# Performance work log

Measured on AMD Instinct MI355X. Metric: run time of the kernel, lower is better.

## Reference

```python
"""Hybrid decoder layer: parallel head groups of multi-head latent attention (MLA,
DeepSeek-V3 style, decoupled rotary key) and forgetting attention (FoX), both
widened Mamba-block style with a SiLU gate path, one combined input projection,
one output projection, sandwich RMSNorm around the single mixer sub-layer.

Inputs:
  x          (BATCH, SEQ, D_MODEL) float32   residual stream
  positions  (BATCH, SEQ) int32              token positions (rotary in MLA heads)
  per-layer parameters stacked on a leading DEPTH axis.
Output:
  (BATCH, SEQ, D_MODEL)
"""
import jax, jax.numpy as jnp
from jax import lax
import numpy as np

D_MODEL = 2048
BATCH = 4
SEQ = 4096
DEPTH = 1

Q_BLOCK = 128
HEAD_WIDTH = 128
MLA_HEADS = (D_MODEL // 2) // HEAD_WIDTH
MLA_NOPE_DIM = 128
MLA_ROPE_DIM = 64
MLA_V_DIM = 128
MLA_QK_DIM = MLA_NOPE_DIM + MLA_ROPE_DIM
MLA_Q_RANK = 768
MLA_KV_RANK = 512
MLA_WIDTH = MLA_HEADS * MLA_V_DIM
FOX_HEADS = (D_MODEL // 2) // HEAD_WIDTH
FOX_HEAD_DIM = HEAD_WIDTH
FOX_WIDTH = FOX_HEADS * FOX_HEAD_DIM
D_MIX = MLA_WIDTH + FOX_WIDTH
ROPE_THETA = 10000.0
NORM_EPS = 1e-6
IN_SPLITS = (MLA_Q_RANK, MLA_KV_RANK, MLA_ROPE_DIM, MLA_WIDTH,
             FOX_WIDTH, FOX_WIDTH, FOX_WIDTH, FOX_HEADS, FOX_WIDTH)
D_IN = (MLA_Q_RANK + MLA_KV_RANK + MLA_ROPE_DIM + MLA_WIDTH
        + 4 * FOX_WIDTH + FOX_HEADS)


def _rms_norm(x, g):
    xf = x.astype(jnp.float32)
    y = xf * lax.rsqrt(jnp.mean(xf * xf, axis=-1, keepdims=True) + NORM_EPS)
    return (y * g.astype(jnp.float32)).astype(x.dtype)


def _rope_angles(positions, dim):
    inv_freq = ROPE_THETA ** (-jnp.arange(0, dim, 2, dtype=jnp.float32) / dim)
    ang = positions.astype(jnp.float32)[..., None] * inv_freq
    return jnp.cos(ang), jnp.sin(ang)


def _apply_rope(x, cos, sin):
    xf = x.astype(jnp.float32)
    half = xf.shape[-1] // 2
    x1, x2 = xf[..., :half], xf[..., half:]
    out = jnp.concatenate([x1 * cos - x2 * sin, x2 * cos + x1 * sin], axis=-1)
    return out.astype(x.dtype)


def _causal_block_sweep(score_fn, v):
    """Causal softmax attention over 128-query blocks.
    score_fn(start) -> float32 logits (B, H, Q_BLOCK, S); v: (B, S, H, dv).
    Returns (B, S, H*dv)."""
    b, seq = v.shape[0], v.shape[1]
    n_blocks = seq // Q_BLOCK
    key_pos = jnp.arange(seq)

    def one_block(i):
        start = i * Q_BLOCK
        logits = score_fn(start)
        q_pos = start + jnp.arange(Q_BLOCK)
        logits = jnp.where(key_pos[None, :] <= q_pos[:, None], logits, -jnp.inf)
        p = jax.nn.softmax(logits, axis=-1).astype(v.dtype)
        return jnp.einsum('bhqs,bshd->bqhd', p, v)

    out = lax.map(one_block, jnp.arange(n_blocks))
    return out.transpose(1, 0, 2, 3, 4).reshape(b, seq, -1)


def _mla_branch(q_lat, kv_lat, k_rope_raw, g_q, w_uq, g_kv, w_ukv, cos, sin):
    b, s, _ = q_lat.shape
    q = (_rms_norm(q_lat, g_q) @ w_uq).reshape(b, s, MLA_HEADS, MLA_QK_DIM)
    q_nope = q[..., :MLA_NOPE_DIM]
    q_rope = _apply_rope(q[..., MLA_NOPE_DIM:], cos[:, :, None, :], sin[:, :, None, :])
    kv = (_rms_norm(kv_lat, g_kv) @ w_ukv).reshape(b, s, MLA_HEADS, MLA_NOPE_DIM + MLA_V_DIM)
    k_nope, v = kv[..., :MLA_NOPE_DIM], kv[..., MLA_NOPE_DIM:]
    k_rope = _apply_rope(k_rope_raw, cos, sin)
    scale = MLA_QK_DIM ** -0.5

    def score(start):
        qn = lax.dynamic_slice_in_dim(q_nope, start, Q_BLOCK, axis=1)
        qr = lax.dynamic_slice_in_dim(q_rope, start, Q_BLOCK, axis=1)
        s_nope = jnp.einsum('bqhd,bshd->bhqs', qn, k_nope, preferred_element_type=jnp.float32)
        s_rope = jnp.einsum('bqhr,bsr->bhqs', qr, k_rope, preferred_element_type=jnp.float32)
        return (s_nope + s_rope) * scale

    return _causal_block_sweep(score, v)


def _fox_branch(q, k, v, f_logit, b_forget):
    b, s, _ = q.shape
    q = q.reshape(b, s, FOX_HEADS, FOX_HEAD_DIM)
    k = k.reshape(b, s, FOX_HEADS, FOX_HEAD_DIM)
    v = v.reshape(b, s, FOX_HEADS, FOX_HEAD_DIM)
    log_f = jax.nn.log_sigmoid(f_logit.astype(jnp.float32) + b_forget.astype(jnp.float32))
    c = jnp.cumsum(log_f, axis=1).transpose(0, 2, 1)
    scale = FOX_HEAD_DIM ** -0.5

    def score(start):
        qb = lax.dynamic_slice_in_dim(q, start, Q_BLOCK, axis=1)
        cq = lax.dynamic_slice_in_dim(c, start, Q_BLOCK, axis=2)
        logits = jnp.einsum('bqhd,bshd->bhqs', qb, k, preferred_element_type=jnp.float32) * scale
        return logits + cq[:, :, :, None] - c[:, :, None, :]

    return _causal_block_sweep(score, v)


def _hybrid_layer(x, cos, sin, g_pre, w_in, g_q, w_uq, g_kv, w_ukv, b_forget, w_out, g_post):
    h = _rms_norm(x, g_pre)
    proj = h @ w_in
    split_points = np.cumsum(IN_SPLITS)[:-1].tolist()
    (q_lat, kv_lat, k_rope_raw, gate_mla,
     fq, fk, fv, f_logit, gate_fox) = jnp.split(proj, split_points, axis=-1)
    o_mla = _mla_branch(q_lat, kv_lat, k_rope_raw, g_q, w_uq, g_kv, w_ukv, cos, sin) * jax.nn.silu(gate_mla)
    o_fox = _fox_branch(fq, fk, fv, f_logit, b_forget) * jax.nn.silu(gate_fox)
    o = jnp.concatenate([o_mla, o_fox], axis=-1) @ w_out
    return x + _rms_norm(o, g_post)


def setup_inputs(seed: int = 0) -> dict:
    key = jax.random.key(seed)
    ks = jax.random.split(key, 12)
    f32 = jnp.float32
    x = jax.random.normal(ks[0], (BATCH, SEQ, D_MODEL), f32)
    offsets = jax.random.randint(ks[1], (BATCH, 1), 0, 1024, dtype=jnp.int32)
    positions = jnp.arange(SEQ, dtype=jnp.int32)[None, :] + offsets
    g_pre = 1.0 + 0.02 * jax.random.normal(ks[2], (DEPTH, D_MODEL), f32)
    w_in = jax.random.normal(ks[3], (DEPTH, D_MODEL, D_IN), f32) * D_MODEL ** -0.5
    g_q_latent = 1.0 + 0.02 * jax.random.normal(ks[4], (DEPTH, MLA_Q_RANK), f32)
    w_uq = jax.random.normal(ks[5], (DEPTH, MLA_Q_RANK, MLA_HEADS * MLA_QK_DIM), f32) * MLA_Q_RANK ** -0.5
    g_kv_latent = 1.0 + 0.02 * jax.random.normal(ks[6], (DEPTH, MLA_KV_RANK), f32)
    w_ukv = jax.random.normal(ks[7], (DEPTH, MLA_KV_RANK, MLA_HEADS * (MLA_NOPE_DIM + MLA_V_DIM)), f32) * MLA_KV_RANK ** -0.5
    b_forget = 3.0 + 0.1 * jax.random.normal(ks[8], (DEPTH, FOX_HEADS), f32)
    w_out = jax.random.normal(ks[9], (DEPTH, D_MIX, D_MODEL), f32) * D_MIX ** -0.5
    g_post = 1.0 + 0.02 * jax.random.normal(ks[10], (DEPTH, D_MODEL), f32)
    return {"x": x, "positions": positions, "g_pre": g_pre, "w_in": w_in,
            "g_q_latent": g_q_latent, "w_uq": w_uq, "g_kv_latent": g_kv_latent,
            "w_ukv": w_ukv, "b_forget": b_forget, "w_out": w_out, "g_post": g_post}


def reference(x, positions, g_pre, w_in, g_q_latent, w_uq, g_kv_latent, w_ukv, b_forget, w_out, g_post):
    cos, sin = _rope_angles(positions, MLA_ROPE_DIM)
    for l in range(DEPTH):
        x = _hybrid_layer(x, cos, sin, g_pre[l], w_in[l], g_q_latent[l], w_uq[l],
                          g_kv_latent[l], w_ukv[l], b_forget[l], w_out[l], g_post[l])
    return x
```

## Files before the change

### kernel.hip

```cpp
#include <hip/hip_runtime.h>
#include <hip/hip_cooperative_groups.h>
#include <cstdio>
#include <cstdint>
namespace cg = cooperative_groups;

#ifndef PROBE_REP0
#define PROBE_REP0 1
#endif
#ifndef PROBE_REP1
#define PROBE_REP1 1
#endif
#ifndef PROBE_REP2
#define PROBE_REP2 1
#endif
#ifndef PROBE_REP3
#define PROBE_REP3 1
#endif
#ifndef PROBE_REP4
#define PROBE_REP4 1
#endif
#ifndef PROBE_REP5
#define PROBE_REP5 1
#endif
#ifndef PROBE_ABL
// ... 237 lines not shown
#pragma unroll
        for (int ai = 0; ai < 2; ++ai)
#pragma unroll
            for (int m = 0; m < 4; ++m) { const int row = row0 + ai * 128 + m * 16; float rs = rstd_x[row]; if (mode == 2) rs *= C2F;
                bf16* rowp = base + (size_t)row * ld + col0; float ss = 0.f;
#pragma unroll
                for (int bj = 0; bj < 2; ++bj) { f32x4 v0 = acc[ai][bj][m][0] * rs, v1 = acc[ai][bj][m][1] * rs;
                    ss += (v0[0] * v0[0] + v0[1] * v0[1]) + (v0[2] * v0[2] + v0[3] * v0[3]) + (v1[0] * v1[0] + v1[1] * v1[1]) + (v1[2] * v1[2] + v1[3] * v1[3]);
                    if (mode == 1) {
#pragma unroll
                        for (int e = 0; e < 4; ++e) { v0[e] = silu_f(v0[e]); v1[e] = silu_f(v1[e]); } }
                    *(u32x4*)(rowp + bj * 128) = pack8f(v0, v1); }
                if (part) { ss += __shfl_xor(ss, 16); ss += __shfl_xor(ss, 32); if (fq == 0) part[(size_t)row * nslot + slot0 + wc] = ss; } }
    }
};
struct EpiQ {
    static constexpr bool PERM = true, AFTER_DRAIN = false;
    const float* partq; bf16* Qm; const float *cosT, *sinT;
    __device__ __forceinline__ void operator()(const af4 (&acc)[2][2][4][2], const pg8::Unit& u, int wr, int wc, int fr, int fq) const {
        const int pn = u.pn; const int row0 = u.pm * 256 + wr * 64 + fr;
#pragma unroll
        for (int ai = 0; ai < 2; ++ai)
#pragma unroll
            for (int m = 0; m < 4; ++m) { const int row = row0 + ai * 128 + m * 16;
                const f32x4 pa = *(const f32x4*)(partq + (size_t)row * 12), pb = *(const f32x4*)(partq + (size_t)row * 12 + 4), pc = *(const f32x4*)(partq + (size_t)row * 12 + 8);
                const float ssq = ((pa[0] + pa[1]) + (pa[2] + pa[3])) + ((pb[0] + pb[1]) + (pb[2] + pb[3])) + ((pc[0] + pc[1]) + (pc[2] + pc[3]));
                const float rs = C2M / sqrtf(ssq * (1.f / 768.f) + EPS);
                if (pn < 4) {
#pragma unroll
                    for (int bj = 0; bj < 2; ++bj) *(u32x4*)(Qm + (size_t)row * 1536 + (2 * pn + bj) * 192 + wc * 32 + 8 * fq) = pack8f(acc[ai][bj][m][0] * rs, acc[ai][bj][m][1] * rs);
                } else { const int head = 4 * (pn - 4) + wc; f32x4 o1[2], o2[2];
#pragma unroll
                    for (int n = 0; n < 2; ++n) { const f32x4 c = *(const f32x4*)(cosT + (size_t)row * 32 + 8 * fq + 4 * n), s = *(const f32x4*)(sinT + (size_t)row * 32 + 8 * fq + 4 * n);
                        const f32x4 x1 = acc[ai][0][m][n] * rs, x2 = acc[ai][1][m][n] * rs; o1[n] = x1 * c - x2 * s; o2[n] = x2 * c + x1 * s; }
                    bf16* qp = Qm + (size_t)row * 1536 + head * 192 + 128 + 8 * fq;
                    *(u32x4*)qp = pack8f(o1[0], o1[1]); *(u32x4*)(qp + 32) = pack8f(o2[0], o2[1]); } }
    }
};
struct EpiKV {
    static constexpr bool PERM = true, AFTER_DRAIN = false;
    const float* partkv; bf16 *Km, *Vm;
    __device__ __forceinline__ void operator()(const af4 (&acc)[2][2][4][2], const pg8::Unit& u, int wr, int wc, int fr, int fq) const {
        const int pn = u.pn; const int row0 = u.pm * 256 + wr * 64 + fr;
#pragma unroll
        for (int ai = 0; ai < 2; ++ai)
#pragma unroll
            for (int m = 0; m < 4; ++m) { const int row = row0 + ai * 128 + m * 16;
                const f32x4 pa = *(const f32x4*)(partkv + (size_t)row * 8), pb = *(const f32x4*)(partkv + (size_t)row * 8 + 4);
                const float ssq = ((pa[0] + pa[1]) + (pa[2] + pa[3])) + ((pb[0] + pb[1]) + (pb[2] + pb[3]));
                const float rs = 1.f / sqrtf(ssq * (1.f / 512.f) + EPS);
                *(u32x4*)(Km + (size_t)row * 1536 + pn * 192 + wc * 32 + 8 * fq) = pack8f(acc[ai][0][m][0] * rs, acc[ai][0][m][1] * rs);
                *(u32x4*)(Vm + (size_t)row * 1024 + pn * 128 + wc * 32 + 8 * fq) = pack8f(acc[ai][1][m][0] * rs, acc[ai][1][m][1] * rs); }
    }
};
struct EpiOut {
    static constexpr bool PERM = true, AFTER_DRAIN = false;
    bf16* Y; float* party;
    __device__ __forceinline__ void operator()(const af4 (&acc)[2][2][4][2], const pg8::Unit& u, int wr, int wc, int fr, int fq) const {
        const int pn = u.pn; const int row0 = u.pm * 256 + wr * 64 + fr; const int col0 = pn * 256 + wc * 32 + 8 * fq;
#pragma unroll
        for (int ai = 0; ai < 2; ++ai)
#pragma unroll
            for (int m = 0; m < 4; ++m) { const int row = row0 + ai * 128 + m * 16; float ss = 0.f;
#pragma unroll
                for (int bj = 0; bj < 2; ++bj) { const f32x4 v0 = acc[ai][bj][m][0], v1 = acc[ai][bj][m][1];
                    ss += (v0[0] * v0[0] + v0[1] * v0[1]) + (v0[2] * v0[2] + v0[3] * v0[3]) + (v1[0] * v1[0] + v1[1] * v1[1]) + (v1[2] * v1[2] + v1[3] * v1[3]);
                    *(u32x4*)(Y + (size_t)row * 2048 + col0 + bj * 128) = pack8f(v0, v1); }
                ss += __shfl_xor(ss, 16); ss += __shfl_xor(ss, 32); if (fq == 0) party[(size_t)row * 32 + pn * 4 + wc] = ss; }
    }
};

namespace att {
constexpr int KVBLK = 64, QBLK = 32, QB = 256;
constexpr int SHM_K = 24576, SHM_V = 16384;
constexpr int NRING = 3;
constexpr int OFF_K = 0, OFF_V = NRING * SHM_K, OFF_CK = OFF_V + NRING * SHM_V, OFF_WS = OFF_CK + 1024, OFF_QP = OFF_WS + 2048;
constexpr float THR = 20.f;
#define KSWZ(row, colB) ((row) * 256 + ((colB) ^ (((row) & 7) << 4)))
#define SBAR() __builtin_amdgcn_sched_barrier(0)
__device__ __forceinline__ int v_st(int k, int c) { const int kk = (k & ~0xC) | ((k & 4) << 1) | ((k & 8) >> 1); return ((kk >> 3) * 4 + (c >> 5)) * 512 + ((kk & 7) * 32 + (c & 31)) * 2; }
__device__ __forceinline__ int v_rd_base(int lane) { return ((lane & 3) << 3) | (((lane >> 2) & 3) << 6) | (((lane >> 4) & 1) << 5) | (((lane >> 5) & 1) << 8); }
constexpr int v_rd_off(int d0, int ks, int half) { return d0 * 512 + ks * 4096 + half * 2048; }
__device__ __forceinline__ int crow(int r, int hi) { return (r & 3) + 8 * (r >> 2) + 4 * hi; }
__device__ __forceinline__ unsigned cvtpk(float lo, float hi) { unsigned r; asm volatile("v_cvt_pk_bf16_f32 %0, %1, %2" : "=v"(r) : "v"(lo), "v"(hi)); return r; }

__device__ __forceinline__ void mask_tile(f32x16& p0, f32x16& p1, int dq) {
    const float NEG = -__builtin_inff();
#pragma unroll
    for (int r = 0; r < 16; ++r) { const int c = (r & 3) + 8 * (r >> 2);
        if (dq - c < 0) p0[r] = NEG;
        if (dq - c - 32 < 0) p1[r] = NEG; }
}
__device__ __forceinline__ void softmax_tile(f32x16& p0, f32x16& p1, float cq, float& m_reg, float& l_reg, float& alpha, bf16x8& pa0, bf16x8& pa1, bf16x8& pa2, bf16x8& pa3) {
    float ma = __builtin_fmaxf(__builtin_fmaxf(p0[0], p0[1]), p0[2]), mb = __builtin_fmaxf(__builtin_fmaxf(p1[0], p1[1]), p1[2]);
#pragma unroll
    for (int r = 3; r < 15; r += 2) { ma = __builtin_fmaxf(__builtin_fmaxf(ma, p0[r]), p0[r + 1]); mb = __builtin_fmaxf(__builtin_fmaxf(mb, p1[r]), p1[r + 1]); }
    float pmax = __builtin_fmaxf(__builtin_fmaxf(ma, mb), __builtin_fmaxf(p0[15], p1[15]));
    { auto rr = __builtin_amdgcn_permlane32_swap(__float_as_uint(pmax), __float_as_uint(pmax), false, false);
      pmax = fmaxf(__uint_as_float(rr[0]), __uint_as_float(rr[1])); }
    pmax += cq;
    float mn;
    if (__builtin_expect(__all(pmax - m_reg <= THR), 1)) { mn = m_reg; alpha = 1.f; }
    else { mn = fmaxf(m_reg, pmax); alpha = __builtin_amdgcn_exp2f(m_reg - mn); m_reg = mn; }
    const float sh = mn - cq;
#pragma unroll
    for (int r = 0; r < 16; ++r) { p0[r] = __builtin_amdgcn_exp2f(p0[r] - sh); p1[r] = __builtin_amdgcn_exp2f(p1[r] - sh); }
    float ps = 0.f;
#pragma unroll
    for (int r = 0; r < 16; ++r) ps += p0[r];
#pragma unroll
    for (int r = 0; r < 16; ++r) ps += p1[r];
    { auto rr = __builtin_amdgcn_permlane32_swap(__float_as_uint(ps), __float_as_uint(ps), false, false);
      ps = __uint_as_float(rr[0]) + __uint_as_float(rr[1]); }
    l_reg = l_reg * alpha + ps;
#define PK4(P, B_, OUT) do { unsigned a0 = cvtpk(P[B_+0], P[B_+1]), a1 = cvtpk(P[B_+2], P[B_+3]);                          \
        unsigned b0 = cvtpk(P[B_+4], P[B_+5]), b1 = cvtpk(P[B_+6], P[B_+7]);                                             \
        auto r0 = __builtin_amdgcn_permlane32_swap(a0, b0, false, false); auto r1 = __builtin_amdgcn_permlane32_swap(a1, b1, false, false); \
        u32x4 w = {r0[0], r1[0], r0[1], r1[1]}; OUT = *reinterpret_cast<bf16x8*>(&w); } while (0)
    PK4(p0, 0, pa0); PK4(p0, 8, pa1); PK4(p1, 0, pa2); PK4(p1, 8, pa3);
#undef PK4
}
template <int DQK, int NPARK>
__device__ __forceinline__ void qkt(f32x16& p0, f32x16& p1, const char* Kb, int r32, int hi, const bf16x8* qr, const char* qpk) {
    constexpr int ND = DQK / 16, NQR = ND - NPARK;
    p0 = f32x16{}; p1 = f32x16{};
    const char* kb[4];
#pragma unroll
    for (int dd = 0; dd < 4; ++dd) kb[dd] = Kb + KSWZ(r32, (dd * 16 + hi * 8) * 2);
    const char* kr = Kb + 16384 + r32 * 128;
    const int rx = (r32 & 7) << 4;
    bf16x8 kf[3][2], qf[3];
#define QK_LD(set, d_) do { \
            if ((d_) < 8) { const char* a_ = kb[(d_) & 3] + ((d_) >> 2) * 128; kf[set][0] = *reinterpret_cast<const bf16x8*>(a_); kf[set][1] = *reinterpret_cast<const bf16x8*>(a_ + 32 * 256); } \
            else { const char* a_ = kr + (((((d_) - 8) * 16 + hi * 8) * 2) ^ rx); kf[set][0] = *reinterpret_cast<const bf16x8*>(a_); kf[set][1] = *reinterpret_cast<const bf16x8*>(a_ + 32 * 128); } \
            if ((d_) >= NQR) qf[set] = *reinterpret_cast<const bf16x8*>(qpk + ((d_) - NQR) * 1024); } while (0)
    QK_LD(0, 0); QK_LD(1, 1); SBAR();
#pragma unroll
    for (int d = 0; d < ND; ++d) {
        const int cs = d % 3;
        if (d + 2 < ND) { const int ns = (d + 2) % 3; if (ns == 0) QK_LD(0, d + 2); else if (ns == 1) QK_LD(1, d + 2); else QK_LD(2, d + 2); SBAR(); }
        const bf16x8 q = (d < NQR) ? qr[d < NQR ? d : 0] : qf[cs];
        p0 = __builtin_amdgcn_mfma_f32_32x32x16_bf16(kf[cs][0], q, p0, 0, 0, 0);
        p1 = __builtin_amdgcn_mfma_f32_32x32x16_bf16(kf[cs][1], q, p1, 0, 0, 0);
        SBAR();
    }
#undef QK_LD
}
template <int VOFF>
__device__ __forceinline__ void pv_tile(f32x16* o, int vb0, bf16x8 pa0, bf16x8 pa1, bf16x8 pa2, bf16x8 pa3) {
#define TRRD(dst, off) asm volatile("ds_read_b64_tr_b16 %0, %1 offset:%2" : "=&v"(dst) : "v"(vb0), "i"(off) : "memory")
#define PV_D0(d0) do { s16x4 l0, l1, l2, l3, h0, h1, h2, h3; constexpr int b_ = VOFF + v_rd_off(d0, 0, 0); \
        TRRD(l0, b_); TRRD(h0, b_ + 2048); TRRD(l1, b_ + 4096); TRRD(h1, b_ + 6144); TRRD(l2, b_ + 8192); TRRD(h2, b_ + 10240); TRRD(l3, b_ + 12288); TRRD(h3, b_ + 14336); \
        asm volatile("s_waitcnt lgkmcnt(0)" ::: "memory"); SBAR(); \
        o[d0] = __builtin_amdgcn_mfma_f32_32x32x16_bf16(pa0, (bf16x8){l0[0], l0[1], l0[2], l0[3], h0[0], h0[1], h0[2], h0[3]}, o[d0], 0, 0, 0);   \
        o[d0] = __builtin_amdgcn_mfma_f32_32x32x16_bf16(pa1, (bf16x8){l1[0], l1[1], l1[2], l1[3], h1[0], h1[1], h1[2], h1[3]}, o[d0], 0, 0, 0);   \
        o[d0] = __builtin_amdgcn_mfma_f32_32x32x16_bf16(pa2, (bf16x8){l2[0], l2[1], l2[2], l2[3], h2[0], h2[1], h2[2], h2[3]}, o[d0], 0, 0, 0);   \
        o[d0] = __builtin_amdgcn_mfma_f32_32x32x16_bf16(pa3, (bf16x8){l3[0], l3[1], l3[2], l3[3], h3[0], h3[1], h3[2], h3[3]}, o[d0], 0, 0, 0); } while (0)
    PV_D0(0); PV_D0(1); PV_D0(2); PV_D0(3);
#undef PV_D0
#undef TRRD
}

#define RD128(dst, addr, off) asm volatile("ds_read_b128 %0, %1 offset:%2" : "=&v"(dst) : "v"(addr), "i"(off) : "memory")
#define RDTR(dst, addr, off) asm volatile("ds_read_b64_tr_b16 %0, %1 offset:%2" : "=&v"(dst) : "v"(addr), "i"(off) : "memory")
#define WAITK(n, x) asm volatile("s_waitcnt lgkmcnt(%1)" : "+v"(x) : "n"(n) : "memory")
#define WAITKQ(n, x, q) asm volatile("s_waitcnt lgkmcnt(%2)" : "+v"(x), "+v"(q) : "n"(n) : "memory")
#define WAITV(n, x, y) asm volatile("s_waitcnt lgkmcnt(%2)" : "+v"(x), "+v"(y) : "n"(n) : "memory")

__device__ __forceinline__ void mblock_mla_q(f32x16& p0, f32x16& p1, f32x16* o, const bf16x8* qr, bf16x8 pa0, bf16x8 pa1, bf16x8 pa2, bf16x8 pa3, const unsigned* kbv, const unsigned* krv, unsigned qpkv, unsigned vbv) {
    bf16x8 ksl[5], qsl[3]; s16x4 vlo[5], vhi[5];
    p0 = f32x16{}; p1 = f32x16{};
    RD128(ksl[0], kbv[0], 0);
    RD128(ksl[1], kbv[0], 8192);
    RD128(ksl[2], kbv[1], 0);
    RD128(ksl[3], kbv[1], 8192);
    RD128(ksl[4], kbv[2], 0);
    WAITK(4, ksl[0]); p0 = __builtin_amdgcn_mfma_f32_32x32x16_bf16(ksl[0], qr[0], p0, 0, 0, 0);
    RD128(ksl[0], kbv[2], 8192);
    WAITK(4, ksl[1]); p1 = __builtin_amdgcn_mfma_f32_32x32x16_bf16(ksl[1], qr[0], p1, 0, 0, 0);
    RD128(ksl[1], kbv[3], 0);
    WAITK(4, ksl[2]); p0 = __builtin_amdgcn_mfma_f32_32x32x16_bf16(ksl[2], qr[1], p0, 0, 0, 0);
    RD128(ksl[2], kbv[3], 8192);
    WAITK(4, ksl[3]); p1 = __builtin_amdgcn_mfma_f32_32x32x16_bf16(ksl[3], qr[1], p1, 0, 0, 0);
    RD128(ksl[3], kbv[0], 128);
    WAITK(4, ksl[4]); p0 = __builtin_amdgcn_mfma_f32_32x32x16_bf16(ksl[4], qr[2], p0, 0, 0, 0);
    RD128(ksl[4], kbv[0], 8320);
    WAITK(4, ksl[0]); p1 = __builtin_amdgcn_mfma_f32_32x32x16_bf16(ksl[0], qr[2], p1, 0, 0, 0);
    RD128(ksl[0], kbv[1], 128);
    WAITK(4, ksl[1]); p0 = __builtin_amdgcn_mfma_f32_32x32x16_bf16(ksl[1], qr[3], p0, 0, 0, 0);
    RD128(ksl[1], kbv[1], 8320);
    WAITK(4, ksl[2]); p1 = __builtin_amdgcn_mfma_f32_32x32x16_bf16(ksl[2], qr[3], p1, 0, 0, 0);
    RD128(ksl[2], kbv[2], 128);
    WAITK(4, ksl[3]); p0 = __builtin_amdgcn_mfma_f32_32x32x16_bf16(ksl[3], qr[4], p0, 0, 0, 0);
    RD128(ksl[3], kbv[2], 8320);
    WAITK(4, ksl[4]); p1 = __builtin_amdgcn_mfma_f32_32x32x16_bf16(ksl[4], qr[4], p1, 0, 0, 0);
    RD128(ksl[4], kbv[3], 128);
    WAITK(4, ksl[0]); p0 = __builtin_amdgcn_mfma_f32_32x32x16_bf16(ksl[0], qr[5], p0, 0, 0, 0);
    RD128(ksl[0], kbv[3], 8320);
    WAITK(4, ksl[1]); p1 = __builtin_amdgcn_mfma_f32_32x32x16_bf16(ksl[1], qr[5], p1, 0, 0, 0);
    RD128(ksl[1], krv[0], 0); RD128(qsl[2], qpkv, 0);
    WAITK(5, ksl[2]); p0 = __builtin_amdgcn_mfma_f32_32x32x16_bf16(ksl[2], qr[6], p0, 0, 0, 0);
    RD128(ksl[2], krv[0], 4096);
    WAITK(5, ksl[3]); p1 = __builtin_amdgcn_mfma_f32_32x32x16_bf16(ksl[3], qr[6], p1, 0, 0, 0);
    RD128(ksl[3], krv[1], 0); RD128(qsl[0], qpkv, 1024);
    WAITK(6, ksl[4]); p0 = __builtin_amdgcn_mfma_f32_32x32x16_bf16(ksl[4], qr[7], p0, 0, 0, 0);
    RD128(ksl[4], krv[1], 4096);
    WAITK(6, ksl[0]); p1 = __builtin_amdgcn_mfma_f32_32x32x16_bf16(ksl[0], qr[7], p1, 0, 0, 0);
    RD128(ksl[0], krv[2], 0); RD128(qsl[1], qpkv, 2048);
    WAITKQ(6, ksl[1], qsl[2]); p0 = __builtin_amdgcn_mfma_f32_32x32x16_bf16(ksl[1], qsl[2], p0, 0, 0, 0);
    RD128(ksl[1], krv[2], 4096);
    WAITKQ(6, ksl[2], qsl[2]); p1 = __builtin_amdgcn_mfma_f32_32x32x16_bf16(ksl[2], qsl[2], p1, 0, 0, 0);
    RD128(ksl[2], krv[3], 0); RD128(qsl[2], qpkv, 3072);
    WAITKQ(6, ksl[3], qsl[0]); p0 = __builtin_amdgcn_mfma_f32_32x32x16_bf16(ksl[3], qsl[0], p0, 0, 0, 0);
    RD128(ksl[3], krv[3], 4096);
    WAITKQ(6, ksl[4], qsl[0]); p1 = __builtin_amdgcn_mfma_f32_32x32x16_bf16(ksl[4], qsl[0], p1, 0, 0, 0);
    WAITKQ(4, ksl[0], qsl[1]); p0 = __builtin_amdgcn_mfma_f32_32x32x16_bf16(ksl[0], qsl[1], p0, 0, 0, 0);
    WAITKQ(3, ksl[1], qsl[1]); p1 = __builtin_amdgcn_mfma_f32_32x32x16_bf16(ksl[1], qsl[1], p1, 0, 0, 0);
    WAITKQ(1, ksl[2], qsl[2]); p0 = __builtin_amdgcn_mfma_f32_32x32x16_bf16(ksl[2], qsl[2], p0, 0, 0, 0);
    WAITKQ(0, ksl[3], qsl[2]); p1 = __builtin_amdgcn_mfma_f32_32x32x16_bf16(ksl[3], qsl[2], p1, 0, 0, 0);
}
__device__ __forceinline__ void mblock_fox_q(f32x16& p0, f32x16& p1, f32x16* o, const bf16x8* qr, bf16x8 pa0, bf16x8 pa1, bf16x8 pa2, bf16x8 pa3, const unsigned* kbv, const unsigned* krv, unsigned qpkv, unsigned vbv) {
    bf16x8 ksl[5], qsl[3]; s16x4 vlo[5], vhi[5];
    p0 = f32x16{}; p1 = f32x16{};
    RD128(ksl[0], kbv[0], 0);
    RD128(ksl[1], kbv[0], 8192);
    RD128(ksl[2], kbv[1], 0);
    RD128(ksl[3], kbv[1], 8192);
    RD128(ksl[4], kbv[2], 0);
    WAITK(4, ksl[0]); p0 = __builtin_amdgcn_mfma_f32_32x32x16_bf16(ksl[0], qr[0], p0, 0, 0, 0);
    RD128(ksl[0], kbv[2], 8192);
    WAITK(4, ksl[1]); p1 = __builtin_amdgcn_mfma_f32_32x32x16_bf16(ksl[1], qr[0], p1, 0, 0, 0);
    RD128(ksl[1], kbv[3], 0);
    WAITK(4, ksl[2]); p0 = __builtin_amdgcn_mfma_f32_32x32x16_bf16(ksl[2], qr[1], p0, 0, 0, 0);
    RD128(ksl[2], kbv[3], 8192);
    WAITK(4, ksl[3]); p1 = __builtin_amdgcn_mfma_f32_32x32x16_bf16(ksl[3], qr[1], p1, 0, 0, 0);
    RD128(ksl[3], kbv[0], 128); RD128(qsl[1], qpkv, 0);
    WAITK(5, ksl[4]); p0 = __builtin_amdgcn_mfma_f32_32x32x16_bf16(ksl[4], qr[2], p0, 0, 0, 0);
    RD128(ksl[4], kbv[0], 8320);
    WAITK(5, ksl[0]); p1 = __builtin_amdgcn_mfma_f32_32x32x16_bf16(ksl[0], qr[2], p1, 0, 0, 0);
    RD128(ksl[0], kbv[1], 128); RD128(qsl[2], qpkv, 1024);
    WAITK(6, ksl[1]); p0 = __builtin_amdgcn_mfma_f32_32x32x16_bf16(ksl[1], qr[3], p0, 0, 0, 0);
    RD128(ksl[1], kbv[1], 8320);
    WAITK(6, ksl[2]); p1 = __builtin_amdgcn_mfma_f32_32x32x16_bf16(ksl[2], qr[3], p1, 0, 0, 0);
    RD128(ksl[2], kbv[2], 128); RD128(qsl[0], qpkv, 2048);
    WAITKQ(6, ksl[3], qsl[1]); p0 = __builtin_amdgcn_mfma_f32_32x32x16_bf16(ksl[3], qsl[1], p0, 0, 0, 0);
    RD128(ksl[3], kbv[2], 8320);
    WAITKQ(6, ksl[4], qsl[1]); p1 = __builtin_amdgcn_mfma_f32_32x32x16_bf16(ksl[4], qsl[1], p1, 0, 0, 0);
    RD128(ksl[4], kbv[3], 128); RD128(qsl[1], qpkv, 3072);
    WAITKQ(6, ksl[0], qsl[2]); p0 = __builtin_amdgcn_mfma_f32_32x32x16_bf16(ksl[0], qsl[2], p0, 0, 0, 0);
    RD128(ksl[0], kbv[3], 8320);
    WAITKQ(6, ksl[1], qsl[2]); p1 = __builtin_amdgcn_mfma_f32_32x32x16_bf16(ksl[1], qsl[2], p1, 0, 0, 0);
    WAITKQ(4, ksl[2], qsl[0]); p0 = __builtin_amdgcn_mfma_f32_32x32x16_bf16(ksl[2], qsl[0], p0, 0, 0, 0);
    WAITKQ(3, ksl[3], qsl[0]); p1 = __builtin_amdgcn_mfma_f32_32x32x16_bf16(ksl[3], qsl[0], p1, 0, 0, 0);
    WAITKQ(1, ksl[4], qsl[1]); p0 = __builtin_amdgcn_mfma_f32_32x32x16_bf16(ksl[4], qsl[1], p0, 0, 0, 0);
    WAITKQ(0, ksl[0], qsl[1]); p1 = __builtin_amdgcn_mfma_f32_32x32x16_bf16(ksl[0], qsl[1], p1, 0, 0, 0);
}
#undef RD128
#undef RDTR
#undef WAITK
#undef WAITKQ
#undef WAITV

template <int DQK, bool FOX, int ABL = 0>
__device__ __forceinline__ void attn_unit(char* lds, const bf16* Q, int ldq, const bf16* K, int ldk, const bf16* V, int ldv, const float* cfs, const bf16* Gp, bf16* Op, int qb) {
    const int tid = threadIdx.x, wid = __builtin_amdgcn_readfirstlane(tid >> 6), lane = tid & 63, r32 = lane & 31, hi = lane >> 5;
    const bool grpA = wid < 4; const int w4 = wid & 3;
    const int q0 = qb * QB, NT = 4 * (qb + 1);
    char* K_lds = lds + OFF_K; char* V_lds = lds + OFF_V; float* ck_l = (float*)(lds + OFF_CK);
    float* wsf = (float*)(lds + OFF_WS) + wid * 64; float* li_l = wsf; float* al_l = wsf + 32;
    constexpr int NPARK = 4, NQR = DQK / 16 - NPARK;
    bf16x8 qr[NQR];
    char* qpk = lds + OFF_QP + wid * 4096 + (hi * 32 + r32) * 16;
    unsigned koff, kroff = 0, voff;
    { const int row = 4 * w4 + (lane >> 4), c = (lane & 15) ^ (row & 7); koff = (unsigned)(row * ldk + c * 8) * 2u; }
    { const int s0 = 2 * w4 + (lane >> 5), kk = 8 * (s0 >> 2) + ((lane & 31) >> 2), k = (kk & ~0xC) | ((kk & 4) << 1) | ((kk & 8) >> 1); voff = (unsigned)(k * ldv + 32 * (s0 & 3) + 8 * (lane & 3)) * 2u; }
    if constexpr (DQK == 192) { const int row = 8 * w4 + (lane >> 3), c = (lane & 7) ^ (row & 7); kroff = (unsigned)(row * ldk + 128 + c * 8) * 2u; }
    const int vb0 = (int)(uintptr_t)V_lds + v_rd_base(lane);
    LAS unsigned char* ldsl = (LAS unsigned char*)(uintptr_t)(unsigned)(uintptr_t)lds;
    unsigned kb0[4], kr0[4];
#pragma unroll
    for (int i = 0; i < 4; ++i) { const unsigned xo = (unsigned)((i * 32 + hi * 16) ^ ((r32 & 7) << 4)); kb0[i] = (unsigned)(uintptr_t)K_lds + r32 * 256 + xo; kr0[i] = (unsigned)(uintptr_t)K_lds + 16384 + r32 * 128 + xo; }
    const unsigned qpkv = (unsigned)(uintptr_t)qpk;
#define DMA_K(t, bf) do { const char* kt_ = (const char*)K + (size_t)(t) * KVBLK * ldk * 2; \
        _Pragma("unroll") for (int j_ = 0; j_ < 4; ++j_) \
            __builtin_amdgcn_global_load_lds((const unsigned*)(kt_ + koff + (size_t)j_ * 16 * ldk * 2), (LAS unsigned*)(ldsl + OFF_K + (bf) * SHM_K + (w4 + 4 * j_) * 1024), 16, 0, 0); \
        if constexpr (DQK == 192) { _Pragma("unroll") for (int j_ = 0; j_ < 2; ++j_) \
            __builtin_amdgcn_global_load_lds((const unsigned*)(kt_ + kroff + (size_t)j_ * 32 * ldk * 2), (LAS unsigned*)(ldsl + OFF_K + (bf) * SHM_K + 16384 + (w4 + 4 * j_) * 1024), 16, 0, 0); } \
        if constexpr (FOX) { __builtin_amdgcn_global_load_lds((const unsigned*)(cfs + (t) * KVBLK + lane), (LAS unsigned*)(ldsl + OFF_CK + ((t) & 3) * 256), 4, 0, 0); } } while (0)
#define DMA_V(t, bf) do { const char* vt_ = (const char*)V + (size_t)(t) * KVBLK * ldv * 2; \
        _Pragma("unroll") for (int j_ = 0; j_ < 4; ++j_) \
            __builtin_amdgcn_global_load_lds((const unsigned*)(vt_ + voff + (size_t)j_ * 16 * ldv * 2), (LAS unsigned*)(ldsl + OFF_V + (bf) * SHM_V + (w4 + 4 * j_) * 1024), 16, 0, 0); } while (0)
#define BAR_L() asm volatile("s_waitcnt lgkmcnt(0)\n\ts_barrier" ::: "memory")
#define BAR_VL() asm volatile("s_waitcnt vmcnt(0) lgkmcnt(0)\n\ts_barrier" ::: "memory")
    constexpr int NDK = 4 + (DQK == 192 ? 2 : 0) + (FOX ? 1 : 0), NDV = 4;
#define BAR_VN(n) asm volatile("s_waitcnt vmcnt(%0) lgkmcnt(0)\n\ts_barrier" :: "n"(n) : "memory")
    if (grpA) { DMA_K(0, 0); DMA_K(1, 1); DMA_V(0, 0); }
    { const bf16* qp = Q + (size_t)(q0 + wid * QBLK + r32) * ldq + hi * 8;
#pragma unroll
      for (int d0 = 0; d0 < NQR; ++d0) qr[d0] = *(const bf16x8*)(qp + d0 * 16);
#pragma unroll
      for (int d0 = 0; d0 < NPARK; ++d0) *(bf16x8*)(qpk + d0 * 1024) = *(const bf16x8*)(qp + (NQR + d0) * 16); }
    float cq = 0.f; if constexpr (FOX) cq = cfs[q0 + wid * QBLK + r32];
    BAR_VL();
    if (!grpA) BAR_L();
    float m_reg = -1e30f, l_reg = 0.f; f32x16 o[4] = {}; f32x16 p0 = {}, p1 = {}; bf16x8 pa0 = {}, pa1 = {}, pa2 = {}, pa3 = {};
#define ACTW(tt) ((tt) - (NT - 4) < 0 || 64 * ((tt) - (NT - 4)) <= 32 * wid + 31)
    int rc = 0, rp = 2, rn = 1;
#pragma unroll 1
    for (int t = 0; t < NT; ++t) {
        if (grpA && !(ABL & 1)) { if (t + 2 < NT) DMA_K(t + 2, rp); if (t + 1 < NT) DMA_V(t + 1, rn); }
        const int jb_ = t - (NT - 4); const bool act_ = ACTW(t);
        if (act_ && !(ABL & 4)) { unsigned kbv[4], krv[4];
#pragma unroll
            for (int i = 0; i < 4; ++i) { kbv[i] = kb0[i] + rc * SHM_K; krv[i] = kr0[i] + rc * SHM_K; }
            if constexpr (DQK == 192) mblock_mla_q(p0, p1, o, qr, pa0, pa1, pa2, pa3, kbv, krv, qpkv, 0u); else mblock_fox_q(p0, p1, o, qr, pa0, pa1, pa2, pa3, kbv, krv, qpkv, 0u); }
        if (t > 0 && ACTW(t - 1) && !(ABL & 4)) { SBAR(); pv_tile<0>(o, vb0 + rp * SHM_V, pa0, pa1, pa2, pa3); }
        BAR_L();
        if (act_ && (ABL & 8)) {
#define PK4(P, B_, OUT) do { unsigned a0 = cvtpk(P[B_+0], P[B_+1]), a1 = cvtpk(P[B_+2], P[B_+3]); unsigned b0 = cvtpk(P[B_+4], P[B_+5]), b1 = cvtpk(P[B_+6], P[B_+7]); \
        auto r0 = __builtin_amdgcn_permlane32_swap(a0, b0, false, false); auto r1 = __builtin_amdgcn_permlane32_swap(a1, b1, false, false); u32x4 w = {r0[0], r1[0], r0[1], r1[1]}; OUT = *reinterpret_cast<bf16x8*>(&w); } while (0)
            PK4(p0, 0, pa0); PK4(p0, 8, pa1); PK4(p1, 0, pa2); PK4(p1, 8, pa3);
#undef PK4
        }
        if (act_ && !(ABL & 2)) { float alpha;
            if constexpr (FOX) { const float* ckp = ck_l + (t & 3) * 64 + 4 * hi;
#pragma unroll
                for (int g_ = 0; g_ < 4; ++g_) { const f32x4 c0 = *(const f32x4*)(ckp + 8 * g_), c1 = *(const f32x4*)(ckp + 32 + 8 * g_);
#pragma unroll
                    for (int e_ = 0; e_ < 4; ++e_) { p0[4 * g_ + e_] -= c0[e_]; p1[4 * g_ + e_] -= c1[e_]; } } }
            if (jb_ >= 0 && 64 * jb_ + 63 > 32 * wid) mask_tile(p0, p1, 32 * wid + r32 - 64 * jb_ - 4 * hi);
            softmax_tile(p0, p1, cq, m_reg, l_reg, alpha, pa0, pa1, pa2, pa3);
            if (__any(alpha < 1.f)) { if (hi == 0) al_l[r32] = alpha; asm volatile("s_waitcnt lgkmcnt(0)" ::: "memory");
#pragma unroll
                for (int d_ = 0; d_ < 4; ++d_)
#pragma unroll
                    for (int r = 0; r < 16; ++r) o[d_][r] *= al_l[crow(r, hi)]; }
        }
        if (ABL & 1) BAR_VN(0); else if (t + 2 < NT) BAR_VN(NDK + NDV); else if (t + 1 < NT) BAR_VN(NDV); else BAR_VN(0);
        rp = rc; rc = rn; rn = (rn == NRING - 1) ? 0 : rn + 1;
    }
    if (ACTW(NT - 1)) { SBAR(); pv_tile<0>(o, vb0 + rp * SHM_V, pa0, pa1, pa2, pa3); }
    if (grpA) BAR_L();
#undef BAR_VN
#undef ACTW
#undef DMA_K
#undef DMA_V
    if (hi == 0) li_l[r32] = l_reg; asm volatile("s_waitcnt lgkmcnt(0)" ::: "memory");
    bf16* stg = (bf16*)(lds + wid * 8192);
    const int lane_e = launder(lane);
#pragma unroll
    for (int r = 0; r < 16; ++r) { const int orow = crow(r, hi); const float rl = __builtin_amdgcn_rcpf(li_l[orow]);
#pragma unroll
        for (int d0 = 0; d0 < 4; ++d0) stg[orow * 128 + d0 * 32 + r32] = (bf16)f2bf(o[d0][r] * rl); }
    asm volatile("s_waitcnt lgkmcnt(0)" ::: "memory");
#pragma unroll
    for (int i = 0; i < 8; ++i) { const int row = i * 4 + (lane_e >> 4), ch = lane_e & 15;
        const u32x4 v = *(const u32x4*)(stg + row * 128 + ch * 8);
        const size_t go = (size_t)(q0 + wid * QBLK + row) * 2048 + ch * 8;
        const u32x4 g = *(const u32x4*)(Gp + go); u32x4 w;
        w.x = cvtpk(bflo(v.x) * bflo(g.x), bfhi(v.x) * bfhi(g.x)); w.y = cvtpk(bflo(v.y) * bflo(g.y), bfhi(v.y) * bfhi(g.y));
        w.z = cvtpk(bflo(v.z) * bflo(g.z), bfhi(v.z) * bfhi(g.z)); w.w = cvtpk(bflo(v.w) * bflo(g.w), bfhi(v.w) * bfhi(g.w));
        *(u32x4*)(Op + go) = w; }
    BAR_VL();
#undef BAR_L
#undef BAR_VL
}
#undef KSWZ
#undef SBAR
}

__device__ __forceinline__ void transpose_item(const float* W, int ldw, int K, const float* g, bf16* WT, int dst_row0, int src_col0, int nvalid, int k0, LAS float* scr, int lane) {
    const int n = lane & 31; const bool ok = (src_col0 >= 0) && (n < nvalid);
    float tv[32];
#pragma unroll
    for (int i = 0; i < 32; ++i) { const int kk = 2 * i + (lane >> 5); tv[i] = ok ? W[(size_t)(k0 + kk) * ldw + src_col0 + n] : 0.f; }
    if (g) {
#pragma unroll
        for (int i = 0; i < 32; ++i) tv[i] *= g[k0 + 2 * i + (lane >> 5)]; }
#pragma unroll
    for (int i = 0; i < 32; ++i) scr[(2 * i + (lane >> 5)) * 33 + n] = tv[i];
    asm volatile("s_waitcnt lgkmcnt(0)" ::: "memory");
    const int c = lane & 7;
#pragma unroll
    for (int j = 0; j < 4; ++j) { const int nn = (lane >> 3) + 8 * j; const LAS float* s = scr + (8 * c) * 33 + nn;
        u32x4 o; o.x = pk2(s[0 * 33], s[1 * 33]); o.y = pk2(s[2 * 33], s[3 * 33]); o.z = pk2(s[4 * 33], s[5 * 33]); o.w = pk2(s[6 * 33], s[7 * 33]);
        *(u32x4*)(WT + (size_t)(dst_row0 + nn) * K + k0 + 8 * c) = o; }
    asm volatile("s_waitcnt lgkmcnt(0)" ::: "memory");
}
__device__ __forceinline__ void win_src(int r0, int& src, int& nv) {
    nv = 32;
    if (r0 < 1280) src = r0;
    else if (r0 < 2304) src = 1344 + (r0 - 1280);
    else if (r0 < 3328) src = 2368 + (r0 - 2304);
    else if (r0 < 4352) src = 3392 + (r0 - 3328);
    else if (r0 < 5376) src = 4416 + (r0 - 4352);
    else if (r0 < 6400) src = 5448 + (r0 - 5376);
    else if (r0 == 6400) src = 1280;
    else if (r0 == 6432) { src = 5440; nv = 8; }
    else if (r0 == 6528) src = 1312;
    else src = -1;
}
__device__ __forceinline__ int wuq_src(int r0) {
    if (r0 < 1024) return (r0 >> 7) * 192 + (r0 & 127);
    const int q = r0 - 1024, t = q >> 8, bj = (q >> 7) & 1, wc = (q >> 5) & 3;
    return (4 * t + wc) * 192 + 128 + 32 * bj;
}


#define XB_TMO      128
#define XB_XCNT(j)  (256  + 64 * (j))
#define XB_XSUB(j)  (1280 + 64 * (j))
#define XB_XGEN(j)  (2304 + 64 * (j))
#define XB_TOP      3328
#define XB_TOPGEN   3392
#define XCD_BAR_WORDS 3456
#define XB_SPIN_CAP (1u << 18)
__device__ __forceinline__ unsigned xb_ld(unsigned* p)              { return __hip_atomic_load(p, __ATOMIC_RELAXED, __HIP_MEMORY_SCOPE_AGENT); }
__device__ __forceinline__ unsigned xb_add(unsigned* p, unsigned v) { return __hip_atomic_fetch_add(p, v, __ATOMIC_RELAXED, __HIP_MEMORY_SCOPE_AGENT); }
__device__ __forceinline__ unsigned xb_xcc_id() { return (unsigned)__builtin_amdgcn_s_getreg((3 << 11) | 20) & 0xFu; }
#define XB_SPIN(cond, bar) do { unsigned _sp = 0; while (cond) { __builtin_amdgcn_s_sleep(1); \
    if ((++_sp & 255u) == 0u) { if (xb_ld(&(bar)[XB_TMO])) break; if (_sp > XB_SPIN_CAP) { atomicAdd(&(bar)[XB_TMO], 1u); break; } } } } while (0)
struct XcdBarrier { unsigned* bar; unsigned x; volatile LAS unsigned* st; };
__device__ __forceinline__ XcdBarrier xcd_barrier_post(unsigned* bar, volatile LAS unsigned* st) {
    XcdBarrier b; b.bar = bar; b.x = xb_xcc_id(); b.st = st;
    if (threadIdx.x == 0) (void)xb_add(&bar[XB_XCNT(b.x)], 1u);
    return b;
}
__device__ __forceinline__ void xcd_barrier_complete(unsigned* bar, unsigned x, unsigned& nloc, unsigned& nx) {
    const unsigned G = gridDim.x * gridDim.y * gridDim.z;
    unsigned sum, cnt, mine, sp = 0u;
    for (;;) {
        sum = 0u; cnt = 0u; mine = 0u;
#pragma unroll
        for (unsigned j = 0; j < 16; ++j) { const unsigned c = xb_ld(&bar[XB_XCNT(j)]); sum += c; cnt += (c > 0u) ? 1u : 0u; mine = (j == x) ? c : mine; }
        if (sum == G) break;
        __builtin_amdgcn_s_sleep(1);
        if ((++sp & 255u) == 0u) { if (xb_ld(&bar[XB_TMO])) break; if (sp > XB_SPIN_CAP) { atomicAdd(&bar[XB_TMO], 1u); break; } }
    }
    nloc = mine > 0u ? mine : 1u; nx = cnt > 0u ? cnt : 1u;
}
__device__ __forceinline__ void xcd_barrier(const XcdBarrier& b) {
    asm volatile("s_waitcnt vmcnt(0)" ::: "memory");
    __syncthreads();
    if (threadIdx.x == 0) {
        unsigned* bar = b.bar;
        __builtin_amdgcn_s_waitcnt(0);
        unsigned nloc = b.st[0], nx = b.st[1];
        if (nloc == 0u) { xcd_barrier_complete(bar, b.x, nloc, nx); b.st[0] = nloc; b.st[1] = nx; }
        const unsigned old = xb_add(&bar[XB_XSUB(b.x)], 1u);
        const unsigned gen = old / nloc;
        if (old + 1u == (gen + 1u) * nloc) {
            __builtin_amdgcn_fence(__ATOMIC_RELEASE, "agent");
            asm volatile("s_waitcnt vmcnt(0)" ::: "memory");
            const unsigned og = xb_add(&bar[XB_TOP], 1u);
            const unsigned tg = og / nx;
            if (og + 1u == (tg + 1u) * nx) xb_add(&bar[XB_TOPGEN], 1u);
            else XB_SPIN(xb_ld(&bar[XB_TOPGEN]) == tg, bar);
            __builtin_amdgcn_fence(__ATOMIC_ACQUIRE, "agent");
            xb_add(&bar[XB_XGEN(b.x)], 1u);
            asm volatile("s_waitcnt vmcnt(0)" ::: "memory");
        } else {
            XB_SPIN(xb_ld(&bar[XB_XGEN(b.x)]) == gen, bar);
            __builtin_amdgcn_fence(__ATOMIC_ACQUIRE, "agent");
            asm volatile("s_waitcnt vmcnt(0)" ::: "memory");
        }
    }
    __syncthreads();
}

struct Args { const float* x; const int* pos; const float* g_pre; const float* w_in; const float* g_q; const float* w_uq; const float* g_kv; const float* w_ukv;
              const float* b_forget; const float* w_out; const float* g_post; float* out; unsigned char* ws; int ph_lo, ph_hi; };

__global__ void __launch_bounds__(512, 2) hybrid_fwd(Args a) {
    extern __shared__ __attribute__((aligned(16))) unsigned char lds[];
    cg::grid_group grid = cg::this_grid();
    const int tid_k = threadIdx.x, lane_k = tid_k & 63, wave = __builtin_amdgcn_readfirstlane(tid_k >> 6);
    const int G = gridDim.x, bx = blockIdx.x; const int vcu = (G % 8 == 0) ? (bx % 8) * (G / 8) + bx / 8 : bx;
    unsigned char* ws = a.ws;
    float* rstd_x = (float*)(ws + WS_RSTDX); float* partq = (float*)(ws + WS_PARTQ); float* partkv = (float*)(ws + WS_PARTKV); float* party = (float*)(ws + WS_PARTY);
    float* flog = (float*)(ws + WS_FLOG); float* cf = (float*)(ws + WS_CF); float* cosT = (float*)(ws + WS_COS); float* sinT = (float*)(ws + WS_SIN);
    bf16* Win_t = (bf16*)(ws + WS_WIN); bf16* Wuq_t = (bf16*)(ws + WS_WUQ); bf16* Wukv_t = (bf16*)(ws + WS_WUKV); bf16* Wout_t = (bf16*)(ws + WS_WOUT);
    bf16* Xb = (bf16*)(ws + WS_XB); bf16* Ob = (bf16*)(ws + WS_O); bf16* qlat = (bf16*)(ws + WS_QLAT); bf16* kvlat = (bf16*)(ws + WS_KVLAT); bf16* Gb = (bf16*)(ws + WS_G);
    bf16* Qf = (bf16*)(ws + WS_QF); bf16* Kf = (bf16*)(ws + WS_KF); bf16* Vf = (bf16*)(ws + WS_VF); bf16* Yb = (bf16*)(ws + WS_Y);
    bf16* Qm = (bf16*)(ws + WS_QM); bf16* Km = (bf16*)(ws + WS_KM); bf16* Vm = (bf16*)(ws + WS_VM);
    const int lo = a.ph_lo, hi = a.ph_hi;
#ifndef PH_MASK
#define PH_MASK 63
#endif
#define IN(k) (((PH_MASK >> (k)) & 1) && lo <= (k) && (k) < hi)
#define BOTH(k) (IN(k) && IN((k) + 1))
    LAS unsigned char* ldsl = (LAS unsigned char*)lds;
    volatile LAS unsigned* bst = (volatile LAS unsigned*)(ldsl + LDS_BYTES - 64);
    if (tid_k < 2) bst[tid_k] = 0u;
    __syncthreads();
    XcdBarrier xbar = xcd_barrier_post((unsigned*)(ws + WS_CTL), bst);

    if (IN(0)) for (int rep_ = 0; rep_ < PROBE_REP0; ++rep_) {
        const int lane = launder(lane_k), tid = launder(tid_k);
        LAS float* scr = (LAS float*)(ldsl + wave * 16384);
        const int gw = vcu * 8 + wave, NGW = G * 8;
        constexpr int I_IN = 32 * 208, I_UQ = 12 * 48, I_UKV = 8 * 64, I_OUT = 32 * 64, NITEMS = I_IN + I_UQ + I_UKV + I_OUT;
        for (int it = gw; it < NITEMS; it += NGW) {
            int r = it;
            if (r < I_IN) { const int kb = r / 208, nb = r % 208; int src, nv; win_src(nb * 32, src, nv); transpose_item(a.w_in, DIN, 2048, a.g_pre, Win_t, nb * 32, src, nv, kb * 64, scr, lane); continue; } r -= I_IN;
            if (r < I_UQ) { const int kb = r / 48, nb = r % 48; transpose_item(a.w_uq, 1536, 768, a.g_q, Wuq_t, nb * 32, wuq_src(nb * 32), 32, kb * 64, scr, lane); continue; } r -= I_UQ;
            if (r < I_UKV) { const int kb = r / 64, nb = r % 64; transpose_item(a.w_ukv, 2048, 512, a.g_kv, Wukv_t, nb * 32, nb * 32, 32, kb * 64, scr, lane); continue; } r -= I_UKV;
            { const int kb = r / 64, nb = r % 64; transpose_item(a.w_out, 2048, 2048, nullptr, Wout_t, nb * 32, nb * 32, 32, kb * 64, scr, lane); }
        }
        for (int m = gw; m < M; m += 2 * NGW) {
            const int m2 = m + NGW;
            const f32x4* xr = (const f32x4*)(a.x + (size_t)m * DM) + lane; const f32x4* xr2 = (const f32x4*)(a.x + (size_t)m2 * DM) + lane; f32x4 v[8], v2[8]; float s = 0.f, s2 = 0.f;
#pragma unroll
            for (int j = 0; j < 8; ++j) { v[j] = __builtin_nontemporal_load(xr + 64 * j); v2[j] = __builtin_nontemporal_load(xr2 + 64 * j); }
#pragma unroll
            for (int j = 0; j < 8; ++j) { s += (v[j][0] * v[j][0] + v[j][1] * v[j][1]) + (v[j][2] * v[j][2] + v[j][3] * v[j][3]); s2 += (v2[j][0] * v2[j][0] + v2[j][1] * v2[j][1]) + (v2[j][2] * v2[j][2] + v2[j][3] * v2[j][3]); }
// ... 159 lines not shown
```

Measured before the change: 1.084 ms.

## Transpose PV MFMA so output rows stay in lanes; drop LDS epilogue staging

Swaps the MFMA operand order in the P·V tile so each lane holds its own query row of the output. That lets the per-row alpha rescale and the final 1/l normalisation use registers instead of an LDS broadcast. The epilogue now writes gated bf16 output straight from registers using permlane32_swap, skipping the LDS staging buffer and its barriers. The prologue is also split so that only the first K tile is prefetched before the Q loads, with the next K and first V DMA issued after. The risks are less coalesced global stores and more reliance on the accumulator layout being correct.

Result: no change. 1.082 ms (-0.2%).

```diff
diff --git a/kernel.hip b/kernel.hip
--- a/kernel.hip
+++ b/kernel.hip
@@ -413,10 +413,10 @@
 #define PV_D0(d0) do { s16x4 l0, l1, l2, l3, h0, h1, h2, h3; constexpr int b_ = VOFF + v_rd_off(d0, 0, 0); \
         TRRD(l0, b_); TRRD(h0, b_ + 2048); TRRD(l1, b_ + 4096); TRRD(h1, b_ + 6144); TRRD(l2, b_ + 8192); TRRD(h2, b_ + 10240); TRRD(l3, b_ + 12288); TRRD(h3, b_ + 14336); \
         asm volatile("s_waitcnt lgkmcnt(0)" ::: "memory"); SBAR(); \
-        o[d0] = __builtin_amdgcn_mfma_f32_32x32x16_bf16(pa0, (bf16x8){l0[0], l0[1], l0[2], l0[3], h0[0], h0[1], h0[2], h0[3]}, o[d0], 0, 0, 0);   \
-        o[d0] = __builtin_amdgcn_mfma_f32_32x32x16_bf16(pa1, (bf16x8){l1[0], l1[1], l1[2], l1[3], h1[0], h1[1], h1[2], h1[3]}, o[d0], 0, 0, 0);   \
-        o[d0] = __builtin_amdgcn_mfma_f32_32x32x16_bf16(pa2, (bf16x8){l2[0], l2[1], l2[2], l2[3], h2[0], h2[1], h2[2], h2[3]}, o[d0], 0, 0, 0);   \
-        o[d0] = __builtin_amdgcn_mfma_f32_32x32x16_bf16(pa3, (bf16x8){l3[0], l3[1], l3[2], l3[3], h3[0], h3[1], h3[2], h3[3]}, o[d0], 0, 0, 0); } while (0)
+        o[d0] = __builtin_amdgcn_mfma_f32_32x32x16_bf16((bf16x8){l0[0], l0[1], l0[2], l0[3], h0[0], h0[1], h0[2], h0[3]}, pa0, o[d0], 0, 0, 0);   \
+        o[d0] = __builtin_amdgcn_mfma_f32_32x32x16_bf16((bf16x8){l1[0], l1[1], l1[2], l1[3], h1[0], h1[1], h1[2], h1[3]}, pa1, o[d0], 0, 0, 0);   \
+        o[d0] = __builtin_amdgcn_mfma_f32_32x32x16_bf16((bf16x8){l2[0], l2[1], l2[2], l2[3], h2[0], h2[1], h2[2], h2[3]}, pa2, o[d0], 0, 0, 0);   \
+        o[d0] = __builtin_amdgcn_mfma_f32_32x32x16_bf16((bf16x8){l3[0], l3[1], l3[2], l3[3], h3[0], h3[1], h3[2], h3[3]}, pa3, o[d0], 0, 0, 0); } while (0)
     PV_D0(0); PV_D0(1); PV_D0(2); PV_D0(3);
 #undef PV_D0
 #undef TRRD
@@ -555,14 +555,15 @@
 #define BAR_VL() asm volatile("s_waitcnt vmcnt(0) lgkmcnt(0)\n\ts_barrier" ::: "memory")
     constexpr int NDK = 4 + (DQK == 192 ? 2 : 0) + (FOX ? 1 : 0), NDV = 4;
 #define BAR_VN(n) asm volatile("s_waitcnt vmcnt(%0) lgkmcnt(0)\n\ts_barrier" :: "n"(n) : "memory")
-    if (grpA) { DMA_K(0, 0); DMA_K(1, 1); DMA_V(0, 0); }
+    if (grpA) DMA_K(0, 0);
     { const bf16* qp = Q + (size_t)(q0 + wid * QBLK + r32) * ldq + hi * 8;
 #pragma unroll
       for (int d0 = 0; d0 < NQR; ++d0) qr[d0] = *(const bf16x8*)(qp + d0 * 16);
 #pragma unroll
       for (int d0 = 0; d0 < NPARK; ++d0) *(bf16x8*)(qpk + d0 * 1024) = *(const bf16x8*)(qp + (NQR + d0) * 16); }
     float cq = 0.f; if constexpr (FOX) cq = cfs[q0 + wid * QBLK + r32];
-    BAR_VL();
+    asm volatile("s_waitcnt vmcnt(0)" ::: "memory");
+    if (grpA) { DMA_K(1, 1); DMA_V(0, 0); BAR_VN(NDK + NDV); } else BAR_VN(0);
     if (!grpA) BAR_L();
     float m_reg = -1e30f, l_reg = 0.f; f32x16 o[4] = {}; f32x16 p0 = {}, p1 = {}; bf16x8 pa0 = {}, pa1 = {}, pa2 = {}, pa3 = {};
 #define ACTW(tt) ((tt) - (NT - 4) < 0 || 64 * ((tt) - (NT - 4)) <= 32 * wid + 31)
@@ -591,11 +592,11 @@
                     for (int e_ = 0; e_ < 4; ++e_) { p0[4 * g_ + e_] -= c0[e_]; p1[4 * g_ + e_] -= c1[e_]; } } }
             if (jb_ >= 0 && 64 * jb_ + 63 > 32 * wid) mask_tile(p0, p1, 32 * wid + r32 - 64 * jb_ - 4 * hi);
             softmax_tile(p0, p1, cq, m_reg, l_reg, alpha, pa0, pa1, pa2, pa3);
-            if (__any(alpha < 1.f)) { if (hi == 0) al_l[r32] = alpha; asm volatile("s_waitcnt lgkmcnt(0)" ::: "memory");
+            if (__any(alpha < 1.f)) {
 #pragma unroll
                 for (int d_ = 0; d_ < 4; ++d_)
 #pragma unroll
-                    for (int r = 0; r < 16; ++r) o[d_][r] *= al_l[crow(r, hi)]; }
+                    for (int r = 0; r < 16; ++r) o[d_][r] *= alpha; }
         }
         if (ABL & 1) BAR_VN(0); else if (t + 2 < NT) BAR_VN(NDK + NDV); else if (t + 1 < NT) BAR_VN(NDV); else BAR_VN(0);
         rp = rc; rc = rn; rn = (rn == NRING - 1) ? 0 : rn + 1;
@@ -606,22 +607,19 @@
 #undef ACTW
 #undef DMA_K
 #undef DMA_V
-    if (hi == 0) li_l[r32] = l_reg; asm volatile("s_waitcnt lgkmcnt(0)" ::: "memory");
-    bf16* stg = (bf16*)(lds + wid * 8192);
-    const int lane_e = launder(lane);
-#pragma unroll
-    for (int r = 0; r < 16; ++r) { const int orow = crow(r, hi); const float rl = __builtin_amdgcn_rcpf(li_l[orow]);
-#pragma unroll
-        for (int d0 = 0; d0 < 4; ++d0) stg[orow * 128 + d0 * 32 + r32] = (bf16)f2bf(o[d0][r] * rl); }
-    asm volatile("s_waitcnt lgkmcnt(0)" ::: "memory");
-#pragma unroll
-    for (int i = 0; i < 8; ++i) { const int row = i * 4 + (lane_e >> 4), ch = lane_e & 15;
-        const u32x4 v = *(const u32x4*)(stg + row * 128 + ch * 8);
-        const size_t go = (size_t)(q0 + wid * QBLK + row) * 2048 + ch * 8;
-        const u32x4 g = *(const u32x4*)(Gp + go); u32x4 w;
-        w.x = cvtpk(bflo(v.x) * bflo(g.x), bfhi(v.x) * bfhi(g.x)); w.y = cvtpk(bflo(v.y) * bflo(g.y), bfhi(v.y) * bfhi(g.y));
-        w.z = cvtpk(bflo(v.z) * bflo(g.z), bfhi(v.z) * bfhi(g.z)); w.w = cvtpk(bflo(v.w) * bflo(g.w), bfhi(v.w) * bfhi(g.w));
-        *(u32x4*)(Op + go) = w; }
+    { const float rl = __builtin_amdgcn_rcpf(l_reg);
+      const size_t rowoff = (size_t)(q0 + wid * QBLK + r32) * 2048;
+      const bf16* gp = Gp + rowoff + 4 * hi; bf16* op = Op + rowoff + 8 * hi;
+#pragma unroll
+      for (int k2 = 0; k2 < 8; ++k2) { const int ka = 2 * k2, kb = 2 * k2 + 1;
+          const u32x2 ga = *(const u32x2*)(gp + 8 * ka), gb = *(const u32x2*)(gp + 8 * kb);
+          const int ra = 4 * (ka & 3), rb = 4 * (kb & 3);
+          unsigned ax = cvtpk(o[ka >> 2][ra] * rl * bflo(ga.x), o[ka >> 2][ra + 1] * rl * bfhi(ga.x)), ay = cvtpk(o[ka >> 2][ra + 2] * rl * bflo(ga.y), o[ka >> 2][ra + 3] * rl * bfhi(ga.y));
+          unsigned bx = cvtpk(o[kb >> 2][rb] * rl * bflo(gb.x), o[kb >> 2][rb + 1] * rl * bfhi(gb.x)), by = cvtpk(o[kb >> 2][rb + 2] * rl * bflo(gb.y), o[kb >> 2][rb + 3] * rl * bfhi(gb.y));
+          { auto sx = __builtin_amdgcn_permlane32_swap(ax, bx, false, false); ax = sx[0]; bx = sx[1]; }
+          { auto sy = __builtin_amdgcn_permlane32_swap(ay, by, false, false); ay = sy[0]; by = sy[1]; }
+          u32x4 w; w.x = ax; w.y = ay; w.z = bx; w.w = by;
+          *(u32x4*)(op + 16 * k2) = w; } }
     BAR_VL();
 #undef BAR_L
 #undef BAR_VL
```
